# Kernel optimization log

Hardware: AMD Instinct MI355X
Metric: run time of the kernel (lower is better)

## Reference

```python
import math
import jax, jax.numpy as jnp
from jax import lax

D_MODEL = 2048
BATCH = 1
SEQ = 8192
DEPTH = 4

HEAD_DIM = 128
A_HEADS = 8
A_WIDTH = A_HEADS * HEAD_DIM
DILATED_BRANCHES = ((128, 1), (512, 4), (2048, 16))
A_QBLOCK = 128
B_WIDTH = D_MODEL - A_WIDTH
B_GROUP = 16
B_GROUPS = B_WIDTH // B_GROUP
B_STATE = 64
DT_MIN = 1e-3
DT_MAX = 1e-1
C_HEADS = D_MODEL // HEAD_DIM
C_WIDTH = C_HEADS * HEAD_DIM
GRID_W = 64
NA_ROWS_MAX = 8
NA_COLS = 16
T5_BUCKETS = 32
T5_MAX_DISTANCE = 1024
D_FF = 4 * D_MODEL
RMS_EPS = 1e-6
NEG_INF = -1e30
N_EVEN = (DEPTH + 1) // 2
N_ODD = DEPTH // 2


def rmsnorm(x, g):
    x32 = x.astype(jnp.float32)
    y = x32 * lax.rsqrt(jnp.mean(x32 * x32, axis=-1, keepdims=True) + RMS_EPS)
    return (y * g.astype(jnp.float32)).astype(x.dtype)


def t5_bucket(rel):
    half = T5_BUCKETS // 2
    max_exact = half // 2
    n = jnp.abs(rel)
    nf = jnp.maximum(n, 1).astype(jnp.float32)
    large = max_exact + (jnp.log(nf / max_exact) / math.log(T5_MAX_DISTANCE / max_exact)
                         * (half - max_exact)).astype(jnp.int32)
    large = jnp.minimum(large, half - 1)
    return jnp.where(rel > 0, half, 0) + jnp.where(n < max_exact, n, large)


def dilated_branch(q, k, v, t5_table, window, dilation):
    b, h, s, hd = q.shape
    half = window // (2 * dilation)
    L = s // dilation
    nb = -(-L // A_QBLOCK)
    lp = nb * A_QBLOCK
    kb_len = A_QBLOCK + 2 * half
    scale = 1.0 / math.sqrt(hd)

    def strided(t):
        return t.reshape(b, h, L, dilation, hd).transpose(0, 1, 3, 2, 4)

    qs = jnp.pad(strided(q), ((0, 0), (0, 0), (0, 0), (0, lp - L), (0, 0)))
    qs = qs.reshape(b, h, dilation, nb, A_QBLOCK, hd)
    pad_k = ((0, 0), (0, 0), (0, 0), (half, lp - L + half), (0, 0))
    key_idx = jnp.arange(nb)[:, None] * A_QBLOCK + jnp.arange(kb_len)[None, :]
    ks = jnp.pad(strided(k), pad_k)[:, :, :, key_idx]
    vs = jnp.pad(strided(v), pad_k)[:, :, :, key_idx]

    off = jnp.arange(kb_len)[None, :] - half - jnp.arange(A_QBLOCK)[:, None]
    bias = jnp.transpose(t5_table[t5_bucket(off * dilation)], (2, 0, 1)).astype(jnp.float32)
    key_pos = key_idx - half
    valid = (jnp.abs(off) <= half)[None] & ((key_pos >= 0) & (key_pos < L))[:, None, :]

    sc = jnp.einsum('bhrnqc,bhrnkc->bhrnqk', qs, ks) * scale + bias[None, :, None, None]
    sc = jnp.where(valid, sc, NEG_INF)
    m = sc.max(axis=-1)
    p = jnp.exp(sc - m[..., None])
    l = p.sum(axis=-1)
    num = jnp.einsum('bhrnqk,bhrnkc->bhrnqc', p, vs)

    def unstride(t):
        t = t.reshape(b, h, dilation, lp, *t.shape[5:])[:, :, :, :L]
        t = jnp.moveaxis(t, 2, 3)
        return t.reshape(b, h, s, *t.shape[4:])

    return unstride(m), unstride(l), unstride(num)


def dilated_attention(q, k, v, t5_table):
    outs = [dilated_branch(q, k, v, t5_table, w, d) for (w, d) in DILATED_BRANCHES]
    m = jnp.stack([o[0] for o in outs])
    l = jnp.stack([o[1] for o in outs])
    num = jnp.stack([o[2] for o in outs])
    wgt = jnp.exp(m - m.max(axis=0, keepdims=True))
    return (wgt[..., None] * num).sum(0) / (wgt * l).sum(0)[..., None]


def s5_direction(u, lam_re, lam_im, log_step, b_re, b_im, c_re, c_im, reverse):
    f32 = jnp.float32
    step = jnp.exp(log_step.astype(f32))[:, None]
    lr = jnp.minimum(lam_re.astype(f32), -1e-4)
    li = lam_im.astype(f32)
    mag = jnp.exp(lr * step)
    ab_re = mag * jnp.cos(li * step)
    ab_im = mag * jnp.sin(li * step)
    den = lr * lr + li * li
    zr = ((ab_re - 1.0) * lr + ab_im * li) / den
    zi = (ab_im * lr - (ab_re - 1.0) * li) / den
    br = b_re.astype(f32)
    bi = b_im.astype(f32)
    bb_re = zr[..., None] * br - zi[..., None] * bi
    bb_im = zr[..., None] * bi + zi[..., None] * br
    bu_re = jnp.einsum('bsgc,gpc->bsgp', u, bb_re)
    bu_im = jnp.einsum('bsgc,gpc->bsgp', u, bb_im)
    a_re = jnp.broadcast_to(ab_re, bu_re.shape)
    a_im = jnp.broadcast_to(ab_im, bu_im.shape)

    def combine(e1, e2):
        a1r, a1i, b1r, b1i = e1
        a2r, a2i, b2r, b2i = e2
        return (a2r * a1r - a2i * a1i,
                a2r * a1i + a2i * a1r,
                a2r * b1r - a2i * b1i + b2r,
                a2r * b1i + a2i * b1r + b2i)

    _, _, xr, xi = lax.associative_scan(combine, (a_re, a_im, bu_re, bu_im), reverse=reverse, axis=1)
    return (jnp.einsum('bsgp,gcp->bsgc', xr, c_re.astype(f32))
            - jnp.einsum('bsgp,gcp->bsgc', xi, c_im.astype(f32)))


def neighbourhood_attention(q, k, v, rpb):
    b, h, s, hd = q.shape
    rows = s // GRID_W
    kr = min(NA_ROWS_MAX, rows)
    scale = 1.0 / math.sqrt(hd)
    r = jnp.arange(rows)
    c = jnp.arange(GRID_W)
    row_start = jnp.clip(r - kr // 2, 0, rows - kr)
    row_idx = row_start[:, None] + jnp.arange(kr)[None, :]
    col_start = jnp.clip(c - NA_COLS // 2, 0, GRID_W - NA_COLS)
    col_ok = (c[None, :] >= col_start[:, None]) & (c[None, :] < col_start[:, None] + NA_COLS)
    col_off = c[None, :] - c[:, None]
    row_off = row_idx - r[:, None]

    qg = q.reshape(b, h, rows, GRID_W, hd)
    kg = k.reshape(b, h, rows, GRID_W, hd)[:, :, row_idx]
    vg = v.reshape(b, h, rows, GRID_W, hd)[:, :, row_idx]
    bias = rpb[:, (row_off + NA_ROWS_MAX - 1)[:, None, :, None],
               jnp.clip(col_off + NA_COLS - 1, 0, 2 * NA_COLS - 2)[None, :, None, :]]
    sc = jnp.einsum('bhrqc,bhrjkc->bhrqjk', qg, kg) * scale + bias[None].astype(jnp.float32)
    sc = jnp.where(col_ok[:, None, :], sc, NEG_INF)
    p = jax.nn.softmax(sc.reshape(b, h, rows, GRID_W, kr * GRID_W), axis=-1).reshape(sc.shape)
    o = jnp.einsum('bhrqjk,bhrjkc->bhrqc', p, vg)
    return o.reshape(b, h, s, hd)


def mixer_ab(xn, w_in, w_out, t5_table, lam_re, lam_im, log_step, b_re, b_im, c_re, c_im, d_skip, w_glu):
    b, s, _ = xn.shape
    f32 = jnp.float32
    proj = xn @ w_in
    q, k, v, u = jnp.split(proj, [A_WIDTH, 2 * A_WIDTH, 3 * A_WIDTH], axis=-1)

    def heads(t):
        return t.astype(f32).reshape(b, s, A_HEADS, HEAD_DIM).transpose(0, 2, 1, 3)

    o_a = dilated_attention(heads(q), heads(k), heads(v), t5_table)
    o_a = o_a.transpose(0, 2, 1, 3).reshape(b, s, A_WIDTH)

    ug = u.astype(f32).reshape(b, s, B_GROUPS, B_GROUP)
    y = (s5_direction(ug, lam_re[0], lam_im[0], log_step[0], b_re, b_im, c_re[0], c_im[0], False)
         + s5_direction(ug, lam_re[1], lam_im[1], log_step[1], b_re, b_im, c_re[1], c_im[1], True)
         + d_skip.astype(f32).reshape(B_GROUPS, B_GROUP) * ug)
    y = jax.nn.gelu(y.reshape(b, s, B_WIDTH))
    o_b = y * jax.nn.sigmoid((y.astype(xn.dtype) @ w_glu).astype(f32))
    merged = jnp.concatenate([o_a, o_b], axis=-1).astype(xn.dtype)
    return merged @ w_out


def mixer_c(xn, w_qkv, w_out, rpb):
    b, s, _ = xn.shape
    q, k, v = jnp.split(xn @ w_qkv, 3, axis=-1)

    def heads(t):
        return t.astype(jnp.float32).reshape(b, s, C_HEADS, HEAD_DIM).transpose(0, 2, 1, 3)

    o = neighbourhood_attention(heads(q), heads(k), heads(v), rpb)
    o = o.transpose(0, 2, 1, 3).reshape(b, s, C_WIDTH).astype(xn.dtype)
    return o @ w_out


def squared_relu_mlp(xn, w1, w2):
    hdn = jnp.square(jax.nn.relu(xn @ w1))
    return hdn @ w2


def setup_inputs(seed: int = 0) -> dict:
    key = jax.random.key(seed)
    ks = jax.random.split(key, 22)
    f32 = jnp.float32
    nrm = lambda k, shape, sc: (jax.random.normal(k, shape, f32) * sc)
    lam_im_init = jnp.pi * jnp.arange(B_STATE, dtype=f32)
    return {
        "x": nrm(ks[0], (BATCH, SEQ, D_MODEL), 1.0),
        "t5_bias": nrm(ks[1], (T5_BUCKETS, A_HEADS), 0.5),
        "ab_w_in": nrm(ks[2], (N_EVEN, D_MODEL, 3 * A_WIDTH + B_WIDTH), D_MODEL ** -0.5),
        "ab_w_out": nrm(ks[3], (N_EVEN, A_WIDTH + B_WIDTH, D_MODEL), (A_WIDTH + B_WIDTH) ** -0.5),
        "s5_lam_re": -0.5 + nrm(ks[4], (N_EVEN, 2, B_GROUPS, B_STATE), 0.01),
        "s5_lam_im": lam_im_init + nrm(ks[5], (N_EVEN, 2, B_GROUPS, B_STATE), 0.01),
        "s5_log_step": jax.random.uniform(ks[6], (N_EVEN, 2, B_GROUPS), f32,
                                          minval=math.log(DT_MIN), maxval=math.log(DT_MAX)),
        "s5_b_re": nrm(ks[7], (N_EVEN, B_GROUPS, B_STATE, B_GROUP), (2 * B_GROUP) ** -0.5),
        "s5_b_im": nrm(ks[8], (N_EVEN, B_GROUPS, B_STATE, B_GROUP), (2 * B_GROUP) ** -0.5),
        "s5_c_re": nrm(ks[9], (N_EVEN, 2, B_GROUPS, B_GROUP, B_STATE), (2 * B_STATE) ** -0.5),
        "s5_c_im": nrm(ks[10], (N_EVEN, 2, B_GROUPS, B_GROUP, B_STATE), (2 * B_STATE) ** -0.5),
        "s5_d": nrm(ks[11], (N_EVEN, B_WIDTH), 1.0),
        "s5_w_glu": nrm(ks[12], (N_EVEN, B_WIDTH, B_WIDTH), B_WIDTH ** -0.5),
        "c_w_qkv": nrm(ks[13], (N_ODD, D_MODEL, 3 * C_WIDTH), D_MODEL ** -0.5),
        "c_w_out": nrm(ks[14], (N_ODD, C_WIDTH, D_MODEL), C_WIDTH ** -0.5),
        "c_rpb": nrm(ks[15], (N_ODD, C_HEADS, 2 * NA_ROWS_MAX - 1, 2 * NA_COLS - 1), 0.5),
        "norm_mix": 1.0 + nrm(ks[16], (DEPTH, D_MODEL), 0.02),
        "norm_mlp": 1.0 + nrm(ks[17], (DEPTH, D_MODEL), 0.02),
        "mlp_w1": nrm(ks[18], (DEPTH, D_MODEL, D_FF), D_MODEL ** -0.5),
        "mlp_w2": nrm(ks[19], (DEPTH, D_FF, D_MODEL), D_FF ** -0.5),
        "norm_final": 1.0 + nrm(ks[20], (D_MODEL,), 0.02),
    }


def reference(x, t5_bias, ab_w_in, ab_w_out, s5_lam_re, s5_lam_im, s5_log_step, s5_b_re, s5_b_im,
              s5_c_re, s5_c_im, s5_d, s5_w_glu, c_w_qkv, c_w_out, c_rpb, norm_mix, norm_mlp,
              mlp_w1, mlp_w2, norm_final):
    for i in range(DEPTH):
        j = i // 2
        hn = rmsnorm(x, norm_mix[i])
        if i % 2 == 0:
            mix = mixer_ab(hn, ab_w_in[j], ab_w_out[j], t5_bias, s5_lam_re[j], s5_lam_im[j],
                           s5_log_step[j], s5_b_re[j], s5_b_im[j], s5_c_re[j], s5_c_im[j],
                           s5_d[j], s5_w_glu[j])
        else:
            mix = mixer_c(hn, c_w_qkv[j], c_w_out[j], c_rpb[j])
        x = x + mix.astype(x.dtype)
        hn = rmsnorm(x, norm_mlp[i])
        x = x + squared_relu_mlp(hn, mlp_w1[i], mlp_w2[i]).astype(x.dtype)
    return rmsnorm(x, norm_final)
```

## Files before the change

### kernel.hip

```cpp
#include <hip/hip_runtime.h>
#include <hip/hip_cooperative_groups.h>
#include <cstdio>
namespace cg = cooperative_groups;

#define LAS __attribute__((address_space(3)))
typedef unsigned short bf16_t;
typedef short bf16x8 __attribute__((ext_vector_type(8)));
typedef short s16x4 __attribute__((ext_vector_type(4)));
typedef float f32x4 __attribute__((ext_vector_type(4)));
typedef float f32x2 __attribute__((ext_vector_type(2)));
typedef unsigned u32x4 __attribute__((ext_vector_type(4)));
typedef unsigned u32x2 __attribute__((ext_vector_type(2)));

constexpr int SEQ = 8192, DM = 2048, DFF = 8192;
constexpr float RMS_EPS = 1e-6f;
constexpr int NTHR = 512;

constexpr size_t SZ_WIN = (size_t)4096 * 2048 * 2, SZ_WOUT = (size_t)2048 * 2048 * 2, SZ_GLU = (size_t)1024 * 1024 * 2;
constexpr size_t SZ_QKV = (size_t)6144 * 2048 * 2, SZ_W1 = (size_t)8192 * 2048 * 2, SZ_W2 = SZ_W1;
constexpr size_t SZ_B3 = (size_t)64 * 512 * 768 * 2, SZ_B1 = (size_t)64 * 256 * 512 * 2;
constexpr size_t WS_CTRL = 0;
constexpr size_t WS_WIN = 16384;
constexpr size_t WS_WOUT = WS_WIN + 2 * SZ_WIN;
constexpr size_t WS_GLU = WS_WOUT + 2 * SZ_WOUT;
// ... 242 lines not shown
    PG8_WAIT_V(6); PG8_BAR;
    for (;;) {
        const bool has_next = S.next(ui + 1, nxt);
        const char* nA = has_next ? (const char*)g.A + (size_t)nxt.pm * tstepA : cA; const char* nB = has_next ? (const char*)g.Bt + (size_t)nxt.pn * tstepB : cB;
        for (int t = 0; t < nt; t += 2) {
            const bool last = (t == nt - 2);
            const char* a1 = cA + (size_t)(t + 1) * kstep;
            const char* a2 = last ? nA : cA + (size_t)(t + 2) * kstep; const char* b2 = last ? nB : cB + (size_t)(t + 2) * kstep;
            const char* a3 = a2 + kstep; const char* b3 = b2 + kstep;
            PG8_LDB(B0, 0, 0); PG8_SCHED; PG8_LDA(At, 0, 0); PG8_STAGE(PG8_SA(1, 1), a1 + hstepA, voffA);
            PG8_WAIT_L(8); PG8_BAR; PG8_WAIT_L(0); PG8_MMA(0, 0, At, B0); PG8_BAR; PG8_SCHED;
            PG8_LDB(B1, 0, 1); PG8_STAGE(PG8_SB(0, 0), b2, voffB);
            PG8_BAR; PG8_WAIT_L(0); PG8_MMA(0, 1, At, B1); PG8_BAR;
            PG8_LDA(At, 0, 1); PG8_STAGE(PG8_SA(0, 0), a2, voffA);
            PG8_BAR; PG8_WAIT_L(0); PG8_MMA(1, 0, At, B0); PG8_BAR; PG8_SCHED;
            PG8_STAGE(PG8_SB(0, 1), b2 + hstepB, voffB);
            PG8_WAIT_V(6); PG8_BAR; PG8_MMA(1, 1, At, B1); PG8_BAR;
            PG8_LDB(B0, 1, 0); PG8_SCHED; PG8_LDA(At, 1, 0); PG8_STAGE(PG8_SA(0, 1), a2 + hstepA, voffA);
            PG8_WAIT_L(8); PG8_BAR; PG8_WAIT_L(0); PG8_MMA(0, 0, At, B0); PG8_BAR; PG8_SCHED;
            PG8_LDB(B1, 1, 1); PG8_STAGE(PG8_SB(1, 0), b3, voffB);
            PG8_BAR; PG8_WAIT_L(0); PG8_MMA(0, 1, At, B1); PG8_BAR;
            PG8_LDA(At, 1, 1); PG8_STAGE(PG8_SA(1, 0), a3, voffA);
            PG8_BAR; PG8_WAIT_L(0); PG8_MMA(1, 0, At, B0); PG8_BAR; PG8_SCHED;
            PG8_STAGE(PG8_SB(1, 1), b3 + hstepB, voffB);
            PG8_WAIT_V(6); PG8_BAR; PG8_MMA(1, 1, At, B1); PG8_BAR;
        }
        E(acc, cur, ui, (const LAS float*)(lds + STAGE_BYTES), wr, wc, fr, fq);
        if (!has_next) break;
#pragma unroll
        for (int a = 0; a < 2; ++a)
#pragma unroll
            for (int b = 0; b < 2; ++b)
#pragma unroll
                for (int m = 0; m < 4; ++m)
#pragma unroll
                    for (int n = 0; n < 2; ++n) acc[a][b][m][n] = (f32x4){0.f, 0.f, 0.f, 0.f};
        cur = nxt; cA = nA; cB = nB; ++ui;
    }
    PG8_WAIT_V(0);
    if (wr == 0) PG8_BAR;
    PG8_BAR;
#undef PG8_SA
#undef PG8_SB
#undef PG8_STAGE
#undef PG8_LDA
#undef PG8_LDB
#undef PG8_MMA
#undef PG8_WAIT_V
#undef PG8_WAIT_L
#undef PG8_BAR
#undef PG8_SCHED
}

constexpr int KSTR = 272, VSTR = 288, AROWS = 272;
constexpr int LDSA_K = 0, LDSA_V = AROWS * KSTR, LDS_TAB = LDSA_V + AROWS * VSTR;
constexpr int LDSC_V = 0, LDSC_K = 192 * VSTR;
constexpr int LDS_BYTES = LDS_TAB + 2048;

constexpr float LOG2E = 1.4426950408889634f, LN2 = 0.6931471805599453f, DEFER_THR = 11.0f;
typedef short v4i16_t __attribute__((ext_vector_type(4)));
__device__ __forceinline__ s16x4 tr_read(LAS const unsigned char* p) { return __builtin_bit_cast(s16x4, __builtin_amdgcn_ds_read_tr16_b64_v4i16((LAS v4i16_t*)p)); }

__device__ __forceinline__ void store_o_rows(bf16_t* rowp, const f32x4 (&O)[8], float inv, int g) {
    bf16_t* p = rowp + 4 * (g & ~1) + 16 * (g & 1);
#pragma unroll
    for (int k = 0; k < 4; ++k) {
        const f32x4 e = O[2 * k] * inv, o = O[2 * k + 1] * inv;
        const unsigned e0 = cvt_pk_bf16(e[0], e[1]), e1 = cvt_pk_bf16(e[2], e[3]), o0 = cvt_pk_bf16(o[0], o[1]), o1 = cvt_pk_bf16(o[2], o[3]);
        auto r0 = __builtin_amdgcn_permlane16_swap(e0, o0, false, false);
        auto r1 = __builtin_amdgcn_permlane16_swap(e1, o1, false, false);
        u32x4 w; w.x = r0[0]; w.y = r1[0]; w.z = r0[1]; w.w = r1[1];
        *(u32x4*)(p + 32 * k) = w;
    }
}
template <int LDS_K>
__device__ __forceinline__ void attn_qk(LAS const unsigned char* lds, int rowa, int rowb, const bf16x8 (&qf)[4], int lane, f32x4& sa, f32x4& sb) {
    const int fr = lane & 15, g = lane >> 4;
    sa = (f32x4){0.f, 0.f, 0.f, 0.f}; sb = sa;
    LAS const unsigned char* pa = lds + LDS_K + (rowa + fr) * KSTR + g * 16;
    LAS const unsigned char* pb = lds + LDS_K + (rowb + fr) * KSTR + g * 16;
#pragma unroll
    for (int s = 0; s < 4; ++s) {
        const bf16x8 ka = *(const LAS bf16x8*)(pa + s * 64), kb = *(const LAS bf16x8*)(pb + s * 64);
        sa = __builtin_amdgcn_mfma_f32_16x16x32_bf16(ka, qf[s], sa, 0, 0, 0);
        sb = __builtin_amdgcn_mfma_f32_16x16x32_bf16(kb, qf[s], sb, 0, 0, 0);
    }
}
template <int LDS_V>
__device__ __forceinline__ void attn_pv(LAS const unsigned char* lds, int rowa, int rowb, const f32x4 sa, const f32x4 sb, f32x4 (&O)[8], float& m_run, float& l_run, int lane) {
    const int g = lane >> 4, ii = lane & 15;
    float mx = fmaxf(fmaxf(fmaxf(sa[0], sa[1]), fmaxf(sa[2], sa[3])), fmaxf(fmaxf(sb[0], sb[1]), fmaxf(sb[2], sb[3])));
    if (__builtin_amdgcn_ballot_w64(mx > m_run + DEFER_THR) != 0ull) {
        mx = fmaxf(mx, __shfl_xor(mx, 16)); mx = fmaxf(mx, __shfl_xor(mx, 32));
        const float m_new = fmaxf(m_run, mx);
        const float alpha = __builtin_amdgcn_exp2f(m_run - m_new);
        l_run *= alpha; m_run = m_new;
#pragma unroll
        for (int cb = 0; cb < 8; ++cb) O[cb] *= alpha;
    }
    float pa[4], pb[4]; float sum = 0.f;
#pragma unroll
    for (int j = 0; j < 4; ++j) { pa[j] = __builtin_amdgcn_exp2f(sa[j] - m_run); pb[j] = __builtin_amdgcn_exp2f(sb[j] - m_run); sum += pa[j] + pb[j]; }
    l_run += sum;
    u32x4 pw; pw.x = cvt_pk_bf16_t(pa[0], pa[1]); pw.y = cvt_pk_bf16_t(pa[2], pa[3]); pw.z = cvt_pk_bf16_t(pb[0], pb[1]); pw.w = cvt_pk_bf16_t(pb[2], pb[3]);
    const bf16x8 pf = __builtin_bit_cast(bf16x8, pw);
    LAS const unsigned char* va = lds + LDS_V + (rowa + 4 * g + (ii >> 2)) * VSTR + (ii & 3) * 8;
// ... 60 lines not shown
    store_o_rows((bf16_t*)NUM + ((size_t)b * SEQ + qpos) * 1024 + h * 128, O, inv, g);
}
__device__ __forceinline__ void attn_a_phase(LAS unsigned char* lds, int first, int stride, int count, const bf16_t* Qb, const bf16_t* Kb, const bf16_t* Vb, const float* t5, float* NUM, float* ML) {
    int tid = threadIdx.x; asm volatile("" : "+v"(tid));
    if (count <= 0) return;
    if (tid < 256) { const int row = 256 + (tid >> 4), ch = tid & 15; const u32x4 z = (u32x4){0u, 0u, 0u, 0u};
        *(LAS u32x4*)(lds + LDSA_K + row * KSTR + ch * 16) = z; *(LAS u32x4*)(lds + LDSA_V + row * VSTR + ch * 16) = z; }
    u32x4 kv[8], vv[8];
    a_load(first, tid, Kb, Vb, kv, vv);
    for (int k = 0; k < count; ++k) {
        const int item = first + k * stride;
        a_store(lds, item, tid, t5, kv, vv);
        __syncthreads();
        bf16x8 qf[4];
        { const AItem a = a_decode(item); const int wid = __builtin_amdgcn_readfirstlane(tid >> 6), lane = tid & 63; const int qpos = (a.nb * 128 + 16 * wid + (lane & 15)) * a.d + a.r;
#pragma unroll
          for (int s = 0; s < 4; ++s) qf[s] = *(const bf16x8*)(Qb + (size_t)qpos * 1024 + a.h * 128 + s * 32 + (lane >> 4) * 8); }
        if (k + 1 < count) a_load(item + stride, tid, Kb, Vb, kv, vv);
        a_compute(lds, item, tid, qf, NUM, ML);
        __syncthreads();
    }
}

__device__ __forceinline__ void attn_a_merge(const float* NUM, const float* ML, bf16_t* MG, int first, int stride, int lo, int hi) {
    const bf16_t* NB = (const bf16_t*)NUM;
    for (int it = lo + first; it < hi; it += stride) {
        const int token = it >> 7, c8 = (it & 127) * 8, h = c8 >> 7;
        const f32x2 a = *(const f32x2*)(ML + ((size_t)(0 * 8 + h) * SEQ + token) * 2), b = *(const f32x2*)(ML + ((size_t)(1 * 8 + h) * SEQ + token) * 2), c = *(const f32x2*)(ML + ((size_t)(2 * 8 + h) * SEQ + token) * 2);
        const float M = fmaxf(a.x, fmaxf(b.x, c.x)); float wa = __expf(a.x - M) * a.y, wb = __expf(b.x - M) * b.y, wc = __expf(c.x - M) * c.y;
        const float inv = 1.0f / (wa + wb + wc); wa *= inv; wb *= inv; wc *= inv;
        const u32x4 na = *(const u32x4*)(NB + ((size_t)0 * SEQ + token) * 1024 + c8), nb = *(const u32x4*)(NB + ((size_t)1 * SEQ + token) * 1024 + c8), nc = *(const u32x4*)(NB + ((size_t)2 * SEQ + token) * 1024 + c8);
        u32x4 w;
#pragma unroll
        for (int e = 0; e < 4; ++e) { const float lo_ = bf_lo(na[e]) * wa + bf_lo(nb[e]) * wb + bf_lo(nc[e]) * wc, hi_ = bf_hi(na[e]) * wa + bf_hi(nb[e]) * wb + bf_hi(nc[e]) * wc; w[e] = cvt_pk_bf16(lo_, hi_); }
        *(u32x4*)(MG + (size_t)token * DM + c8) = w;
    }
}

__device__ __forceinline__ int c_rs0(int item) { const int r0 = 2 * (item >> 4); return (r0 - 4) < 0 ? 0 : ((r0 - 4) > 120 ? 120 : (r0 - 4)); }
__device__ __forceinline__ void c_load(int item, int ci, int tid, const bf16_t* Kb, const bf16_t* Vb, u32x4 (&kv)[6], u32x4 (&vv)[6]) {
    const int h = item & 15, rs0 = c_rs0(item);
#pragma unroll
    for (int it = 0; it < 6; ++it) {
        const int cid = tid + NTHR * it, row = cid >> 4, ch = cid & 15; const int kr = rs0 + 3 * ci + (row >> 6), kc = row & 63;
        if (kr < 128) { const size_t off = ((size_t)(kr * 64 + kc) * DM + h * 128 + ch * 8); kv[it] = *(const u32x4*)(Kb + off); vv[it] = *(const u32x4*)(Vb + off); }
        else { kv[it] = (u32x4){0u, 0u, 0u, 0u}; vv[it] = kv[it]; }
    }
}
__device__ __forceinline__ void c_store(LAS unsigned char* lds, int tid, const u32x4 (&kv)[6], const u32x4 (&vv)[6]) {
#pragma unroll
    for (int it = 0; it < 6; ++it) { const int cid = tid + NTHR * it, row = cid >> 4, ch = cid & 15;
        *(LAS u32x4*)(lds + LDSC_K + row * KSTR + ch * 16) = kv[it]; *(LAS u32x4*)(lds + LDSC_V + row * VSTR + ch * 16) = vv[it]; }
}
__device__ __forceinline__ void attn_c_phase(LAS unsigned char* lds, int first, int stride, const bf16_t* Qb, const bf16_t* Kb, const bf16_t* Vb, const float* rpb, bf16_t* MG) {
    int tid = threadIdx.x; asm volatile("" : "+v"(tid));
    if (first >= 1024) return;
    const int wid = __builtin_amdgcn_readfirstlane(tid >> 6), lane = tid & 63, fr = lane & 15, g = lane >> 4;
    LAS float* tab = (LAS float*)(lds + LDS_TAB);
    const int rsel = wid >> 2, ct = wid & 3;
    const int colbase = (ct == 0) ? 0 : ((ct == 1) ? 8 : ((ct == 2) ? 24 : 32));
    const int qc = 16 * ct + fr; const int cws = (qc - 8) < 0 ? 0 : ((qc - 8) > 48 ? 48 : (qc - 8));
    const float scale = 0.08838834764831845f * LOG2E;
    u32x4 kv[6], vv[6];
    c_load(first, 0, tid, Kb, Vb, kv, vv);
    bf16x8 qf[4]; f32x4 O[8]; float m_run = -1e30f, l_run = 0.f;
    for (int item = first; item < 1024; item += stride) {
        const int h = item & 15, r0 = 2 * (item >> 4), rs0 = c_rs0(item);
        const int qr = r0 + rsel, token = qr * 64 + qc;
        const int rws = (qr - 4) < 0 ? 0 : ((qr - 4) > 120 ? 120 : (qr - 4));
#pragma unroll
        for (int s = 0; s < 4; ++s) qf[s] = *(const bf16x8*)(Qb + (size_t)token * DM + h * 128 + s * 32 + g * 8);
#pragma unroll
        for (int cb = 0; cb < 8; ++cb) O[cb] = (f32x4){0.f, 0.f, 0.f, 0.f};
        m_run = -1e30f; l_run = 0.f;
        for (int ci = 0; ci < 3; ++ci) {
            c_store(lds, tid, kv, vv);
            if (ci == 0 && tid < 465) tab[tid] = rpb[h * 465 + tid] * LOG2E;
            __syncthreads();
            if (ci < 2) c_load(item, ci + 1, tid, Kb, Vb, kv, vv);
            else if (item + stride < 1024) c_load(item + stride, 0, tid, Kb, Vb, kv, vv);
            for (int lr = 0; lr < 3; ++lr) {
                const int kr = rs0 + 3 * ci + lr;
                if (kr < rws || kr >= rws + 8) continue;
                const int rowa = lr * 64 + colbase, rowb = rowa + 16;
                f32x4 sa, sb; attn_qk<LDSC_K>(lds, rowa, rowb, qf, lane, sa, sb);
                const int tb = (kr - qr + 7) * 31 + 15 - qc; const int kc0 = colbase + 4 * g; float ba[4], bb[4];
#pragma unroll
                for (int j = 0; j < 4; ++j) { int ta = tb + kc0 + j; ta = ta < 0 ? 0 : (ta > 464 ? 464 : ta); int t2 = tb + kc0 + 16 + j; t2 = t2 < 0 ? 0 : (t2 > 464 ? 464 : t2); ba[j] = tab[ta]; bb[j] = tab[t2]; }
#pragma unroll
                for (int j = 0; j < 4; ++j) {
                    const bool oka = (unsigned)(kc0 + j - cws) < 16u, okb = (unsigned)(kc0 + 16 + j - cws) < 16u;
                    const float va = fmaf(sa[j], scale, ba[j]), vb = fmaf(sb[j], scale, bb[j]);
                    sa[j] = oka ? va : -INFINITY; sb[j] = okb ? vb : -INFINITY;
                }
                attn_pv<LDSC_V>(lds, rowa, rowb, sa, sb, O, m_run, l_run, lane);
            }
            __syncthreads();
        }
        l_run += __shfl_xor(l_run, 16); l_run += __shfl_xor(l_run, 32);
        const float inv = 1.0f / l_run;
        store_o_rows(MG + (size_t)token * DM + h * 128, O, inv, g);
    }
}

__device__ __forceinline__ void s5_gen(LAS unsigned char* lds, const Params& P, int j, int g) {
    const int tid = threadIdx.x;
    LAS f32x2* pw = (LAS f32x2*)lds;
    LAS f32x2* bb = (LAS f32x2*)(lds + 33792);
    LAS f32x2* cc = (LAS f32x2*)(lds + 33792 + 16384);
    LAS float* kern = (LAS float*)(lds + 33792 + 32768);
    const float* lam_re = P.in[4]; const float* lam_im = P.in[5]; const float* log_step = P.in[6];
    const float* b_re = P.in[7]; const float* b_im = P.in[8]; const float* c_re = P.in[9]; const float* c_im = P.in[10]; const float* dsk = P.in[11];
    for (int e = tid; e < 2 * 33 * 64; e += NTHR) {
        const int pp = e & 63, k = (e >> 6) % 33, dir = e / (33 * 64);
        const int idx = ((j * 2 + dir) * 64 + g) * 64 + pp;
        const float step = expf(log_step[(j * 2 + dir) * 64 + g]); const float lr = fminf(lam_re[idx], -1e-4f), li = lam_im[idx];
        const float rho = lr * step, th = li * step; const float mg = expf((float)k * rho); float sn, cs; sincosf((float)k * th, &sn, &cs);
        f32x2 v; v.x = mg * cs; v.y = mg * sn; pw[e] = v;
    }
    if (tid < 128) {
        const int dir = tid >> 6, pp = tid & 63; const int idx = ((j * 2 + dir) * 64 + g) * 64 + pp;
        const double step = exp((double)log_step[(j * 2 + dir) * 64 + g]); const double lr = fmin((double)lam_re[idx], -1e-4), li = (double)lam_im[idx];
        const double mg = exp(lr * step); const double abr = mg * cos(li * step), abi = mg * sin(li * step); const double den = lr * lr + li * li;
        const float zr = (float)(((abr - 1.0) * lr + abi * li) / den), zi = (float)((abi * lr - (abr - 1.0) * li) / den);
        for (int c = 0; c < 16; ++c) { const float br = b_re[((j * 64 + g) * 64 + pp) * 16 + c], bi = b_im[((j * 64 + g) * 64 + pp) * 16 + c];
            f32x2 v; v.x = zr * br - zi * bi; v.y = zr * bi + zi * br; bb[(dir * 64 + pp) * 16 + c] = v; }
        const double mg32 = exp(32.0 * lr * step); f32x2 a32; a32.x = (float)(mg32 * cos(32.0 * li * step)); a32.y = (float)(mg32 * sin(32.0 * li * step));
        *(f32x2*)(P.ws + WS_A32 + (size_t)idx * 8) = a32;
    }
    for (int e = tid; e < 2 * 16 * 64; e += NTHR) { const int dir = e >> 10, rem = e & 1023; const size_t gi = (size_t)((j * 2 + dir) * 64 + g) * 1024 + rem; f32x2 v; v.x = c_re[gi]; v.y = c_im[gi]; cc[e] = v; }
    __syncthreads();
    for (int e = tid; e < 1024; e += NTHR) {
        const int dir = e >> 9, tau = (e >> 4) & 31, co = e & 15; float acc16[16];
#pragma unroll
        for (int ci = 0; ci < 16; ++ci) acc16[ci] = 0.f;
        for (int pp = 0; pp < 64; ++pp) {
            const f32x2 w = pw[(dir * 33 + tau) * 64 + pp], c = cc[(dir * 16 + co) * 64 + pp];
            const float tr = c.x * w.x - c.y * w.y, ti = c.x * w.y + c.y * w.x;
            const LAS f32x4* bp = (const LAS f32x4*)(bb + (dir * 64 + pp) * 16);
#pragma unroll
            for (int q = 0; q < 8; ++q) { const f32x4 b2 = bp[q]; acc16[2 * q] += tr * b2[0] - ti * b2[1]; acc16[2 * q + 1] += tr * b2[2] - ti * b2[3]; }
        }
#pragma unroll
        for (int q = 0; q < 4; ++q) { f32x4 o; o[0] = acc16[4 * q]; o[1] = acc16[4 * q + 1]; o[2] = acc16[4 * q + 2]; o[3] = acc16[4 * q + 3]; *(LAS f32x4*)(kern + e * 16 + 4 * q) = o; }
    }
    __syncthreads();
    bf16_t* B3 = (bf16_t*)(P.ws + WS_B3 + (size_t)j * SZ_B3) + (size_t)g * 512 * 768;
    for (int ch = tid; ch < 512 * 96; ch += NTHR) {
        const int row = ch / 96, kc = (ch % 96) * 8, t = row >> 4, co = row & 15; float v[8];
// ... 115 lines not shown
#define XB_SPIN_CAP (1u << 18)
__device__ __forceinline__ unsigned xb_ld(unsigned* p)              { return __hip_atomic_load(p, __ATOMIC_RELAXED, __HIP_MEMORY_SCOPE_AGENT); }
__device__ __forceinline__ unsigned xb_add(unsigned* p, unsigned v) { return __hip_atomic_fetch_add(p, v, __ATOMIC_RELAXED, __HIP_MEMORY_SCOPE_AGENT); }
__device__ __forceinline__ unsigned xb_xcc_id() { return (unsigned)__builtin_amdgcn_s_getreg((3 << 11) | 20) & 0xFu; }
#define XB_SPIN(cond, bar) do { unsigned _sp = 0; while (cond) { __builtin_amdgcn_s_sleep(1); \
    if ((++_sp & 255u) == 0u) { if (xb_ld(&(bar)[XB_TMO])) break; if (_sp > XB_SPIN_CAP) { atomicAdd(&(bar)[XB_TMO], 1u); break; } } } } while (0)
struct XcdBarrier { unsigned* bar; unsigned x; volatile LAS unsigned* st; };
__device__ __forceinline__ XcdBarrier xcd_barrier_post(unsigned* bar, volatile LAS unsigned* st) {
    XcdBarrier b; b.bar = bar; b.x = xb_xcc_id(); b.st = st;
    if (threadIdx.x == 0) (void)xb_add(&bar[XB_XCNT(b.x)], 1u);
    return b;
}
__device__ __forceinline__ void xcd_barrier_complete(unsigned* bar, unsigned x, unsigned& nloc, unsigned& nx) {
    const unsigned G = gridDim.x * gridDim.y * gridDim.z;
    unsigned sum, cnt, mine, sp = 0u;
    for (;;) {
        sum = 0u; cnt = 0u; mine = 0u;
#pragma unroll
        for (unsigned j = 0; j < 16; ++j) { const unsigned c = xb_ld(&bar[XB_XCNT(j)]); sum += c; cnt += (c > 0u) ? 1u : 0u; mine = (j == x) ? c : mine; }
        if (sum == G) break;
        __builtin_amdgcn_s_sleep(1);
        if ((++sp & 255u) == 0u) { if (xb_ld(&bar[XB_TMO])) break; if (sp > XB_SPIN_CAP) { atomicAdd(&bar[XB_TMO], 1u); break; } }
    }
    nloc = mine > 0u ? mine : 1u; nx = cnt > 0u ? cnt : 1u;
}
__device__ __forceinline__ void xcd_barrier(const XcdBarrier& b) {
    asm volatile("s_waitcnt vmcnt(0)" ::: "memory");
    __syncthreads();
    if (threadIdx.x == 0) {
        unsigned* bar = b.bar;
        __builtin_amdgcn_s_waitcnt(0);
        unsigned nloc = b.st[0], nx = b.st[1];
        if (nloc == 0u) { xcd_barrier_complete(bar, b.x, nloc, nx); b.st[0] = nloc; b.st[1] = nx; }
        const unsigned old = xb_add(&bar[XB_XSUB(b.x)], 1u);
        const unsigned gen = old / nloc;
        if (old + 1u == (gen + 1u) * nloc) {
            __builtin_amdgcn_fence(__ATOMIC_RELEASE, "agent");
            asm volatile("s_waitcnt vmcnt(0)" ::: "memory");
            const unsigned og = xb_add(&bar[XB_TOP], 1u);
            const unsigned tg = og / nx;
            if (og + 1u == (tg + 1u) * nx) xb_add(&bar[XB_TOPGEN], 1u);
            else XB_SPIN(xb_ld(&bar[XB_TOPGEN]) == tg, bar);
            __builtin_amdgcn_fence(__ATOMIC_ACQUIRE, "agent");
            xb_add(&bar[XB_XGEN(b.x)], 1u);
            asm volatile("s_waitcnt vmcnt(0)" ::: "memory");
        } else {
            XB_SPIN(xb_ld(&bar[XB_XGEN(b.x)]) == gen, bar);
            __builtin_amdgcn_fence(__ATOMIC_ACQUIRE, "agent");
            asm volatile("s_waitcnt vmcnt(0)" ::: "memory");
        }
    }
    __syncthreads();
}
#define GB_WORD(gid) (XCD_BAR_WORDS + 16 * (gid))
__device__ __forceinline__ void group_barrier(unsigned* bar, int gid) {
    asm volatile("s_waitcnt vmcnt(0)" ::: "memory");
    __syncthreads();
    if (threadIdx.x == 0) {
        __builtin_amdgcn_fence(__ATOMIC_RELEASE, "agent");
        asm volatile("s_waitcnt vmcnt(0)" ::: "memory");
        const unsigned old = xb_add(&bar[GB_WORD(gid)], 1u);
        const unsigned target = (old / 8u + 1u) * 8u;
        XB_SPIN(xb_ld(&bar[GB_WORD(gid)]) < target, bar);
        __builtin_amdgcn_fence(__ATOMIC_ACQUIRE, "agent");
        asm volatile("s_waitcnt vmcnt(0)" ::: "memory");
    }
    __syncthreads();
}
constexpr int MERGE_ITEMS = SEQ * 128, MERGE_SPLIT = (MERGE_ITEMS / 16) * 7;
constexpr int LDS_XB = LDS_BYTES - 16;

__global__ void __launch_bounds__(NTHR) hybrid_encoder_fwd(Params P) {
    extern __shared__ __attribute__((aligned(16))) unsigned char lds_raw[];
    LAS unsigned char* lds = (LAS unsigned char*)lds_raw;
    cg::grid_group grid = cg::this_grid();
    if (threadIdx.x == 0) { *(volatile LAS unsigned*)(lds + LDS_XB) = 0u; *(volatile LAS unsigned*)(lds + LDS_XB + 4) = 0u; }
    __syncthreads();
    const XcdBarrier xb = xcd_barrier_post((unsigned*)P.ws, (volatile LAS unsigned*)(lds + LDS_XB));
    const int tid = threadIdx.x, lane = tid & 63, wid = __builtin_amdgcn_readfirstlane(tid >> 6);
    const int bid = blockIdx.x, G = gridDim.x;
    unsigned char* ws = P.ws;
    bf16_t* XG = (bf16_t*)(ws + WS_XG);
    bf16_t* Qb = (bf16_t*)(ws + WS_Q); bf16_t* Kb = (bf16_t*)(ws + WS_K); bf16_t* Vb = (bf16_t*)(ws + WS_V);
    bf16_t* U2 = (bf16_t*)(ws + WS_U2); float* Z = (float*)(ws + WS_Z); bf16_t* Y = (bf16_t*)(ws + WS_Y); bf16_t* MG = (bf16_t*)(ws + WS_MG);
    bf16_t* H = (bf16_t*)(ws + WS_H); float* NUM = (float*)(ws + WS_NUM); float* ML = (float*)(ws + WS_ML); float* SSQ = (float*)(ws + WS_SSQ);
#define GSYNC0() do { asm volatile("s_waitcnt vmcnt(0) lgkmcnt(0)" ::: "memory"); grid.sync(); } while (0)
#define GSYNC() xcd_barrier(xb)
#define GGROUP() group_barrier(xb.bar, gpm)

    {
        {
            const float* x = P.in[0];
            for (int row = bid * 8 + wid; row < SEQ; row += G * 8) {
                float ss = 0.f;
#pragma unroll
                for (int i = 0; i < 8; ++i) { const int c = lane * 4 + 256 * i; const f32x4 v = *(const f32x4*)(x + (size_t)row * DM + c);
                    u32x2 w; w.x = cvt_pk_bf16(v[0], v[1]); w.y = cvt_pk_bf16(v[2], v[3]);
                    const float r0 = bf_lo(w.x), r1 = bf_hi(w.x), r2 = bf_lo(w.y), r3 = bf_hi(w.y); ss += (r0 * r0 + r1 * r1) + (r2 * r2 + r3 * r3);
                    *(u32x2*)(XG + (size_t)row * DM + c) = w; }
                ss += __shfl_xor(ss, 32);
                if (lane < 32) SSQ[(size_t)row * 32 + lane] = ss;
            }
        }
        for (int it = bid; it < 128; it += G) { s5_gen(lds, P, it >> 6, it & 63);
        }
        {
            constexpr int NBATCH = T_ALL / 4, NB1 = 9216;
            if (G > 128) {
                if (bid >= 128) for (int bt = (bid - 128) * 8 + wid; bt < NB1; bt += (G - 128) * 8) {
#pragma unroll 1
                    for (int q = 0; q < 4; ++q) conv_dispatch(P, bt * 4 + q, lane); }
                for (int bt = NB1 + bid * 8 + wid; bt < NBATCH; bt += G * 8) {
#pragma unroll 1
                    for (int q = 0; q < 4; ++q) conv_dispatch(P, bt * 4 + q, lane); }
            } else {
                for (int bt = bid * 8 + wid; bt < NBATCH; bt += G * 8) {
#pragma unroll 1
                    for (int q = 0; q < 4; ++q) conv_dispatch(P, bt * 4 + q, lane); }
            }
        }
    }
    GSYNC0();

    const int gpm = 8 * ((bid & 7) >> 1) + ((bid >> 3) & 7);
    for (int layer = 0; layer < 4; ++layer) {
        const int j = layer >> 1; const bool odd = layer & 1;
        const float* ssq_mix = SSQ + (size_t)(2 * layer) * SEQ * 32; float* ssq_mlp = SSQ + (size_t)(2 * layer + 1) * SEQ * 32; float* ssq_nxt = SSQ + (size_t)(2 * layer + 2) * SEQ * 32;
        {
            Gemm gm; gm.A = XG; gm.Bt = odd ? (const bf16_t*)(ws + WS_QKV + j * SZ_QKV) : (const bf16_t*)(ws + WS_WIN + j * SZ_WIN); gm.lda = DM; gm.ldb = DM; gm.K = DM;
            StaticOrder S; S.init(SEQ, odd ? 6144 : 4096, G, bid);
            EpiIn E; E.Q = Qb; E.K = Kb; E.V = Vb; E.U2 = U2; E.ssq = ssq_mix; E.shift = odd ? 11 : 10; E.ldq = odd ? 2048 : 1024;
            gemm_phase<EpiIn, StaticOrder>(lds, gm, S, E);
        }
        GSYNC();
        if (!odd) {
            {
                Gemm gm; gm.A = U2; gm.Bt = (const bf16_t*)(ws + WS_B1 + j * SZ_B1); gm.lda = 768; gm.ldb = 512; gm.K = 512;
                ListOrder S; S.total = 64; S.G = 64; S.c = bid; S.mode = 0;
                EpiP1 E; E.Z = Z;
                gemm_phase<EpiP1, ListOrder>(lds, gm, S, E);
                if (bid < 64) {
                    asm volatile("s_waitcnt vmcnt(0)" ::: "memory"); __syncthreads();
                    __builtin_amdgcn_fence(__ATOMIC_ACQUIRE, "agent"); asm volatile("s_waitcnt vmcnt(0)" ::: "memory");
                    s5_carry2(P, j, bid);
                    asm volatile("s_waitcnt vmcnt(0)" ::: "memory"); __syncthreads();
                    __builtin_amdgcn_fence(__ATOMIC_ACQUIRE, "agent"); asm volatile("s_waitcnt vmcnt(0)" ::: "memory"); __syncthreads();
                    Gemm g3; g3.A = U2; g3.Bt = (const bf16_t*)(ws + WS_B3 + j * SZ_B3); g3.lda = 768; g3.ldb = 768; g3.K = 768;
                    ListOrder S3; S3.total = 128; S3.G = 64; S3.c = bid; S3.mode = 2;
                    EpiP3 E3; E3.Y = Y;
                    gemm_phase<EpiP3, ListOrder>(lds, g3, S3, E3);
                } else {
                    attn_a_phase(lds, bid - 64, 192, 8, Qb, Kb, Vb, P.in[1], NUM, ML);
                }
            }
            GSYNC();
            {
                Gemm gm; gm.A = Y; gm.Bt = (const bf16_t*)(ws + WS_GLU + j * SZ_GLU); gm.lda = 1024; gm.ldb = 1024; gm.K = 1024;
                StaticOrder S; S.init(SEQ, 1024, G, bid);
                EpiGlu E; E.Y = Y; E.MG = MG;
                gemm_phase<EpiGlu, StaticOrder>(lds, gm, S, E);
                if (bid >= 128) attn_a_merge(NUM, ML, MG, (bid - 128) * NTHR + tid, 128 * NTHR, 0, MERGE_ITEMS);
            }
            GSYNC();
        } else {
            attn_c_phase(lds, bid, G, Qb, Kb, Vb, P.in[15] + (size_t)j * 16 * 465, MG);
            GSYNC();
        }
        {
            Gemm gm; gm.A = MG; gm.Bt = odd ? (const bf16_t*)(ws + WS_COUT + j * SZ_WOUT) : (const bf16_t*)(ws + WS_WOUT + j * SZ_WOUT); gm.lda = DM; gm.ldb = DM; gm.K = DM;
            StaticOrder S; S.init(SEQ, DM, G, bid);
            EpiRes E; E.XB = XG; E.ssq_next = ssq_mlp;
            gemm_phase<EpiRes, StaticOrder>(lds, gm, S, E);
        }
        GGROUP();
        {
            Gemm gm; gm.A = XG; gm.Bt = (const bf16_t*)(ws + WS_W1 + layer * SZ_W1); gm.lda = DM; gm.ldb = DM; gm.K = DM;
            StaticOrder S; S.init(SEQ, DFF, G, bid);
            EpiH E; E.H = H; E.ssq = ssq_mlp;
            gemm_phase<EpiH, StaticOrder>(lds, gm, S, E);
        }
        GGROUP();
        {
            Gemm gm; gm.A = H; gm.Bt = (const bf16_t*)(ws + WS_W2 + layer * SZ_W2); gm.lda = DFF; gm.ldb = DFF; gm.K = DFF;
            StaticOrder S; S.init(SEQ, DM, G, bid);
            EpiRes E; E.XB = XG; E.ssq_next = ssq_nxt;
            gemm_phase<EpiRes, StaticOrder>(lds, gm, S, E);
        }
        if (layer < 3) GGROUP(); else GSYNC();
    }
    {
        const float* ssq = SSQ + (size_t)8 * SEQ * 32; const float* gf = P.in[20];
        for (int row = bid * 8 + wid; row < SEQ; row += G * 8) {
            const float rs = row_rstd(ssq, row);
#pragma unroll
            for (int i = 0; i < 8; ++i) { const int c = lane * 4 + 256 * i;
                const u32x2 xw = *(const u32x2*)(XG + (size_t)row * DM + c); const f32x4 gv = *(const f32x4*)(gf + c);
                f32x4 v; v[0] = bf_lo(xw.x); v[1] = bf_hi(xw.x); v[2] = bf_lo(xw.y); v[3] = bf_hi(xw.y);
                *(f32x4*)(P.out + (size_t)row * DM + c) = v * rs * gv; }
        }
    }
}

extern "C" void kernel_launch(void* const* d_in, const int* in_sizes, int n_in, void* d_out, int out_size, void* d_ws, size_t ws_size, hipStream_t stream) {
    static int grid = 0;
    if (grid == 0) {
        if (n_in != 21 || ws_size < WS_END) { fprintf(stderr, "kernel_launch: need 21 inputs and %zu bytes of workspace (got %d, %zu)\n", (size_t)WS_END, n_in, ws_size); grid = -1; return; }
        int dev = 0, cus = 0, per_cu = 0;
        hipGetDevice(&dev); hipDeviceGetAttribute(&cus, hipDeviceAttributeMultiprocessorCount, dev);
        if (hipFuncSetAttribute((const void*)hybrid_encoder_fwd, hipFuncAttributeMaxDynamicSharedMemorySize, LDS_BYTES) != hipSuccess) { fprintf(stderr, "kernel_launch: hipFuncSetAttribute failed\n"); grid = -1; return; }
        if (hipOccupancyMaxActiveBlocksPerMultiprocessor(&per_cu, (const void*)hybrid_encoder_fwd, NTHR, LDS_BYTES) != hipSuccess || per_cu < 1) { fprintf(stderr, "kernel_launch: occupancy query says %d blocks/CU\n", per_cu); per_cu = 1; }
        (void)hipGetLastError();
        grid = cus;
    }
    if (grid < 0) return;
    hipMemsetAsync((char*)d_ws + WS_CTRL, 0, 16384, stream);
    Params p{};
    for (int i = 0; i < 21; ++i) p.in[i] = (const float*)d_in[i];
    p.out = (float*)d_out; p.ws = (unsigned char*)d_ws; p.coop = 1; p.pad = 0;
    void* args[] = {&p};
    hipError_t e = hipLaunchCooperativeKernel((const void*)hybrid_encoder_fwd, dim3(grid), dim3(NTHR), args, LDS_BYTES, stream);
    if (e != hipSuccess) fprintf(stderr, "cooperative launch failed: %s (grid %d)\n", hipGetErrorString(e), grid);
}
```

Baseline: 3.614 ms.

## Overlap odd-layer MLP weight conversion with neighbourhood attention; use full barriers

Moves the fp32-to-bf16 transpose/convert of the odd layers' MLP weights (W1 with norm gain folded in, and W2) out of the upfront prep phase. It now runs inside the neighbourhood-attention loop, with loads issued before the QK/PV work and stores after it, so the conversion hides under attention. The prep phase shrinks to the remaining tiles. The per-group barriers between the MLP GEMMs are replaced with full grid barriers, which may add sync cost. The tile coverage (1024 items x 8 waves x 2 matrices) must exactly match the weight tiles, otherwise results are wrong.

```diff
diff --git a/kernel.hip b/kernel.hip
--- a/kernel.hip
+++ b/kernel.hip
@@ -318,6 +318,21 @@
 #undef PG8_SCHED
 }
 
+__device__ __forceinline__ void conv_issue(const float* src, int N, int tile, int lane, f32x4 (&v)[8]) {
+    const int tn = N >> 5; const int k0 = (tile / tn) * 64, n0 = (tile % tn) * 32; const int kg = lane & 7, jn = lane >> 3;
+    const float* sp = src + (size_t)(k0 + 8 * kg) * N + n0 + 4 * jn;
+#pragma unroll
+    for (int r = 0; r < 8; ++r) v[r] = *(const f32x4*)(sp + (size_t)r * N);
+}
+__device__ __forceinline__ void conv_finish(bf16_t* dst, int K, int N, int tile, int lane, f32x4 (&v)[8], const float* gk) {
+    const int tn = N >> 5; const int k0 = (tile / tn) * 64, n0 = (tile % tn) * 32; const int kg = lane & 7, jn = lane >> 3;
+    if (gk) { const f32x4 g0 = *(const f32x4*)(gk + k0 + 8 * kg), g1 = *(const f32x4*)(gk + k0 + 8 * kg + 4);
+#pragma unroll
+        for (int r = 0; r < 4; ++r) { v[r] *= g0[r]; v[4 + r] *= g1[r]; } }
+#pragma unroll
+    for (int i = 0; i < 4; ++i) { u32x4 w; w.x = cvt_pk_bf16(v[0][i], v[1][i]); w.y = cvt_pk_bf16(v[2][i], v[3][i]); w.z = cvt_pk_bf16(v[4][i], v[5][i]); w.w = cvt_pk_bf16(v[6][i], v[7][i]);
+        *(u32x4*)(dst + (size_t)(n0 + 4 * jn + i) * K + k0 + 8 * kg) = w; }
+}
 constexpr int KSTR = 272, VSTR = 288, AROWS = 272;
 constexpr int LDSA_K = 0, LDSA_V = AROWS * KSTR, LDS_TAB = LDSA_V + AROWS * VSTR;
 constexpr int LDSC_V = 0, LDSC_K = 192 * VSTR;
@@ -484,7 +499,8 @@
     for (int it = 0; it < 6; ++it) { const int cid = tid + NTHR * it, row = cid >> 4, ch = cid & 15;
         *(LAS u32x4*)(lds + LDSC_K + row * KSTR + ch * 16) = kv[it]; *(LAS u32x4*)(lds + LDSC_V + row * VSTR + ch * 16) = vv[it]; }
 }
-__device__ __forceinline__ void attn_c_phase(LAS unsigned char* lds, int first, int stride, const bf16_t* Qb, const bf16_t* Kb, const bf16_t* Vb, const float* rpb, bf16_t* MG) {
+__device__ __forceinline__ void attn_c_phase(LAS unsigned char* lds, int first, int stride, const bf16_t* Qb, const bf16_t* Kb, const bf16_t* Vb, const float* rpb, bf16_t* MG,
+                                             const float* w1s, bf16_t* w1d, const float* w2s, bf16_t* w2d, const float* g1) {
     int tid = threadIdx.x; asm volatile("" : "+v"(tid));
     if (first >= 1024) return;
     const int wid = __builtin_amdgcn_readfirstlane(tid >> 6), lane = tid & 63, fr = lane & 15, g = lane >> 4;
@@ -511,6 +527,8 @@
             __syncthreads();
             if (ci < 2) c_load(item, ci + 1, tid, Kb, Vb, kv, vv);
             else if (item + stride < 1024) c_load(item + stride, 0, tid, Kb, Vb, kv, vv);
+            f32x4 cv[8]; const int ctile = item * 8 + wid;
+            if (ci == 0) conv_issue(w1s, DFF, ctile, lane, cv); else if (ci == 1) conv_issue(w2s, DM, ctile, lane, cv);
             for (int lr = 0; lr < 3; ++lr) {
                 const int kr = rs0 + 3 * ci + lr;
                 if (kr < rws || kr >= rws + 8) continue;
@@ -527,6 +545,7 @@
                 }
                 attn_pv<LDSC_V>(lds, rowa, rowb, sa, sb, O, m_run, l_run, lane);
             }
+            if (ci == 0) conv_finish(w1d, DM, DFF, ctile, lane, cv, g1); else if (ci == 1) conv_finish(w2d, DFF, DM, ctile, lane, cv, nullptr);
             __syncthreads();
         }
         l_run += __shfl_xor(l_run, 16); l_run += __shfl_xor(l_run, 32);
@@ -748,21 +767,6 @@
     }
     __syncthreads();
 }
-#define GB_WORD(gid) (XCD_BAR_WORDS + 16 * (gid))
-__device__ __forceinline__ void group_barrier(unsigned* bar, int gid) {
-    asm volatile("s_waitcnt vmcnt(0)" ::: "memory");
-    __syncthreads();
-    if (threadIdx.x == 0) {
-        __builtin_amdgcn_fence(__ATOMIC_RELEASE, "agent");
-        asm volatile("s_waitcnt vmcnt(0)" ::: "memory");
-        const unsigned old = xb_add(&bar[GB_WORD(gid)], 1u);
-        const unsigned target = (old / 8u + 1u) * 8u;
-        XB_SPIN(xb_ld(&bar[GB_WORD(gid)]) < target, bar);
-        __builtin_amdgcn_fence(__ATOMIC_ACQUIRE, "agent");
-        asm volatile("s_waitcnt vmcnt(0)" ::: "memory");
-    }
-    __syncthreads();
-}
 constexpr int MERGE_ITEMS = SEQ * 128, MERGE_SPLIT = (MERGE_ITEMS / 16) * 7;
 constexpr int LDS_XB = LDS_BYTES - 16;
 
@@ -782,7 +786,6 @@
     bf16_t* H = (bf16_t*)(ws + WS_H); float* NUM = (float*)(ws + WS_NUM); float* ML = (float*)(ws + WS_ML); float* SSQ = (float*)(ws + WS_SSQ);
 #define GSYNC0() do { asm volatile("s_waitcnt vmcnt(0) lgkmcnt(0)" ::: "memory"); grid.sync(); } while (0)
 #define GSYNC() xcd_barrier(xb)
-#define GGROUP() group_barrier(xb.bar, gpm)
 
     {
         {
@@ -801,24 +804,19 @@
         for (int it = bid; it < 128; it += G) { s5_gen(lds, P, it >> 6, it & 63);
         }
         {
-            constexpr int NBATCH = T_ALL / 4, NB1 = 9216;
-            if (G > 128) {
-                if (bid >= 128) for (int bt = (bid - 128) * 8 + wid; bt < NB1; bt += (G - 128) * 8) {
+            constexpr int PB_PAIR = (T_PAIR - T_W1 - T_W2) / 4, NBATCH = 2 * PB_PAIR, NB1 = 6144;
+#define PREP_TILE(bt) (((bt) / PB_PAIR) * T_PAIR + ((bt) % PB_PAIR) * 4)
+            if (bid >= 128) for (int bt = (bid - 128) * 8 + wid; bt < NB1; bt += (G - 128) * 8) {
 #pragma unroll 1
-                    for (int q = 0; q < 4; ++q) conv_dispatch(P, bt * 4 + q, lane); }
-                for (int bt = NB1 + bid * 8 + wid; bt < NBATCH; bt += G * 8) {
+                for (int q = 0; q < 4; ++q) conv_dispatch(P, PREP_TILE(bt) + q, lane); }
+            for (int bt = NB1 + bid * 8 + wid; bt < NBATCH; bt += G * 8) {
 #pragma unroll 1
-                    for (int q = 0; q < 4; ++q) conv_dispatch(P, bt * 4 + q, lane); }
-            } else {
-                for (int bt = bid * 8 + wid; bt < NBATCH; bt += G * 8) {
-#pragma unroll 1
-                    for (int q = 0; q < 4; ++q) conv_dispatch(P, bt * 4 + q, lane); }
-            }
+                for (int q = 0; q < 4; ++q) conv_dispatch(P, PREP_TILE(bt) + q, lane); }
+#undef PREP_TILE
         }
     }
     GSYNC0();
 
-    const int gpm = 8 * ((bid & 7) >> 1) + ((bid >> 3) & 7);
     for (int layer = 0; layer < 4; ++layer) {
         const int j = layer >> 1; const bool odd = layer & 1;
         const float* ssq_mix = SSQ + (size_t)(2 * layer) * SEQ * 32; float* ssq_mlp = SSQ + (size_t)(2 * layer + 1) * SEQ * 32; float* ssq_nxt = SSQ + (size_t)(2 * layer + 2) * SEQ * 32;
@@ -859,7 +857,8 @@
             }
             GSYNC();
         } else {
-            attn_c_phase(lds, bid, G, Qb, Kb, Vb, P.in[15] + (size_t)j * 16 * 465, MG);
+            attn_c_phase(lds, bid, G, Qb, Kb, Vb, P.in[15] + (size_t)j * 16 * 465, MG,
+                         P.in[18] + (size_t)layer * 2048 * 8192, (bf16_t*)(ws + WS_W1 + layer * SZ_W1), P.in[19] + (size_t)layer * 8192 * 2048, (bf16_t*)(ws + WS_W2 + layer * SZ_W2), P.in[17] + (size_t)layer * DM);
             GSYNC();
         }
         {
@@ -868,21 +867,21 @@
             EpiRes E; E.XB = XG; E.ssq_next = ssq_mlp;
             gemm_phase<EpiRes, StaticOrder>(lds, gm, S, E);
         }
-        GGROUP();
+        GSYNC();
         {
             Gemm gm; gm.A = XG; gm.Bt = (const bf16_t*)(ws + WS_W1 + layer * SZ_W1); gm.lda = DM; gm.ldb = DM; gm.K = DM;
             StaticOrder S; S.init(SEQ, DFF, G, bid);
             EpiH E; E.H = H; E.ssq = ssq_mlp;
             gemm_phase<EpiH, StaticOrder>(lds, gm, S, E);
         }
-        GGROUP();
+        GSYNC();
         {
             Gemm gm; gm.A = H; gm.Bt = (const bf16_t*)(ws + WS_W2 + layer * SZ_W2); gm.lda = DFF; gm.ldb = DFF; gm.K = DFF;
             StaticOrder S; S.init(SEQ, DM, G, bid);
             EpiRes E; E.XB = XG; E.ssq_next = ssq_nxt;
             gemm_phase<EpiRes, StaticOrder>(lds, gm, S, E);
         }
-        if (layer < 3) GGROUP(); else GSYNC();
+        GSYNC();
     }
     {
         const float* ssq = SSQ + (size_t)8 * SEQ * 32; const float* gf = P.in[20];
```

Result: no change. 3.600 ms (-0.4%).
